# Optimization experiments

Measured on AMD Instinct MI355X. Metric: run time of the kernel, lower is better.

## Reference

```python
import jax
import jax.numpy as jnp
from jax import lax
import numpy as np

D_MODEL = 1024
BATCH = 32
SEQ = 256
DEPTH = 2
DEC_BATCH = 2
DEC_SEQ = 4096
PAST_LEN = 256

GRID_W = 64
D_LRU = 1024
LRU_BLOCKS = 8
LRU_BLOCK = D_LRU // LRU_BLOCKS
LRU_CONV_W = 4
LRU_CONV_PAD_L = 2
LRU_C = 8.0
HEAD_DIM = 64
HEADS_B = 8
KV_HEADS_B = 2
HEADS_C = 8
KV_HEADS_C = 2
D_QB = HEADS_B * HEAD_DIM
D_KVB = KV_HEADS_B * HEAD_DIM
D_QC = HEADS_C * HEAD_DIM
D_KVC = KV_HEADS_C * HEAD_DIM
WINDOW = 128
Q_BLOCK = 128
D_FF = 2816
FFN_CONV_W = 3
FFN_CONV_PAD_L = 1
ROPE_THETA = 10000.0
NORM_EPS = 1e-6
NEG_INF = -1e30
IN_SIZES = (D_LRU, D_LRU, D_QB, D_KVB, D_KVB, D_QC, D_KVC, D_KVC, D_MODEL, D_MODEL, D_MODEL)
D_IN = sum(IN_SIZES)


def rmsnorm(x, g):
    xf = x.astype(jnp.float32)
    y = xf * lax.rsqrt(jnp.mean(xf * xf, axis=-1, keepdims=True) + NORM_EPS)
    return (y * g.astype(jnp.float32)).astype(x.dtype)


def adaln_params(cond, w_mod, b_mod):
    m = jax.nn.silu(cond) @ w_mod + b_mod
    return [t[:, None, :] for t in jnp.split(m, 6, axis=-1)]


def modulate(x, g, shift, scale):
    return rmsnorm(x, g) * (1 + scale) + shift


def split_in(z):
    idx = np.cumsum(np.array(IN_SIZES))[:-1].tolist()
    return jnp.split(z, idx, axis=-1)


def dwconv(x, w, b, pad_left):
    k_w = w.shape[0]
    s = x.shape[1]
    xp = jnp.pad(x, ((0, 0), (pad_left, k_w - 1 - pad_left), (0, 0)))
    y = xp[:, 0:s] * w[0] + b
    for k in range(1, k_w):
        y = y + xp[:, k:k + s] * w[k]
    return y


def _rotate(x, pos):
    nf = x.shape[-1] // 2
    inv = ROPE_THETA ** (-jnp.arange(nf, dtype=jnp.float32) / nf)
    ang = pos.astype(jnp.float32)[:, None] * inv[None, :]
    cos = jnp.cos(ang)[None, :, None, :]
    sin = jnp.sin(ang)[None, :, None, :]
    x1, x2 = x[..., :nf], x[..., nf:]
    return jnp.concatenate([x1 * cos - x2 * sin, x1 * sin + x2 * cos], axis=-1)


def axial_rope(x):
    s = x.shape[1]
    rows = s // GRID_W
    row, col = jnp.meshgrid(jnp.arange(rows), jnp.arange(GRID_W), indexing="ij")
    xf = x.astype(jnp.float32)
    half = x.shape[-1] // 2
    y = jnp.concatenate([_rotate(xf[..., :half], row.reshape(-1)),
                         _rotate(xf[..., half:], col.reshape(-1))], axis=-1)
    return y.astype(x.dtype)


def rglru(x, wa, ba, wx, bx, lam, h0, reverse):
    b, s, c = x.shape
    xb = x.reshape(b, s, LRU_BLOCKS, LRU_BLOCK)
    r = jax.nn.sigmoid(jnp.einsum("bsnc,ncd->bsnd", xb, wa).reshape(b, s, c) + ba)
    i = jax.nn.sigmoid(jnp.einsum("bsnc,ncd->bsnd", xb, wx).reshape(b, s, c) + bx)
    log_a = -LRU_C * r.astype(jnp.float32) * jax.nn.softplus(-lam.astype(jnp.float32))
    a = jnp.exp(log_a)
    u = jnp.sqrt(-jnp.expm1(2.0 * log_a)) * (i * x).astype(jnp.float32)

    def step(h, au):
        a_t, u_t = au
        h = a_t * h + u_t
        return h, h

    h_last, hs = lax.scan(step, h0.astype(jnp.float32),
                          (a.transpose(1, 0, 2), u.transpose(1, 0, 2)), reverse=reverse)
    return hs.transpose(1, 0, 2).astype(x.dtype), h_last


def gqa_blocked(q, k, v, sink=None):
    b, s, hq, hd = q.shape
    hkv = k.shape[2]
    g = hq // hkv
    nb = s // Q_BLOCK
    qb = q.reshape(b, nb, Q_BLOCK, hkv, g, hd).transpose(1, 0, 2, 3, 4, 5)
    scale = hd ** -0.5

    def block(qblk):
        sc = jnp.einsum("bqkgd,blkd->bkgql", qblk, k,
                        preferred_element_type=jnp.float32) * scale
        if sink is None:
            p = jax.nn.softmax(sc, axis=-1)
        else:
            sk = jnp.broadcast_to(sink.astype(jnp.float32).reshape(1, hkv, g, 1, 1),
                                  sc.shape[:-1] + (1,))
            p = jax.nn.softmax(jnp.concatenate([sc, sk], axis=-1), axis=-1)[..., :-1]
        return jnp.einsum("bkgql,blkd->bqkgd", p.astype(v.dtype), v)

    o = lax.map(block, qb)
    return o.transpose(1, 0, 2, 3, 4, 5).reshape(b, s, hq * hd)


def window_attn_latent(q, k, v, k_ctx, v_ctx, sink):
    b, s, hq, hd = q.shape
    hkv = k.shape[2]
    g = hq // hkv
    nb = s // WINDOW
    pad = ((0, 0), (WINDOW, WINDOW), (0, 0), (0, 0))
    kp = jnp.pad(k, pad).reshape(b, nb + 2, WINDOW, hkv, hd)
    vp = jnp.pad(v, pad).reshape(b, nb + 2, WINDOW, hkv, hd)
    k_band = jnp.concatenate([kp[:, :-2], kp[:, 1:-1], kp[:, 2:]], axis=2)
    v_band = jnp.concatenate([vp[:, :-2], vp[:, 1:-1], vp[:, 2:]], axis=2)
    qb = q.reshape(b, nb, WINDOW, hkv, g, hd)
    scale = hd ** -0.5
    s_lat = jnp.einsum("bnqkgd,bnlkd->bnkgql", qb, k_band,
                       preferred_element_type=jnp.float32) * scale
    blk = jnp.arange(nb)[:, None, None] * WINDOW
    q_abs = blk + jnp.arange(WINDOW)[None, :, None]
    k_abs = blk + jnp.arange(3 * WINDOW)[None, None, :] - WINDOW
    valid = (jnp.abs(q_abs - k_abs) <= WINDOW) & (k_abs >= 0) & (k_abs < s)
    s_lat = jnp.where(valid[None, :, None, None], s_lat, NEG_INF)
    s_ctx = jnp.einsum("bnqkgd,blkd->bnkgql", qb, k_ctx,
                       preferred_element_type=jnp.float32) * scale
    sk = jnp.broadcast_to(sink.astype(jnp.float32).reshape(1, 1, hkv, g, 1, 1),
                          s_ctx.shape[:-1] + (1,))
    p = jax.nn.softmax(jnp.concatenate([s_lat, s_ctx, sk], axis=-1), axis=-1)
    p_lat = p[..., :3 * WINDOW].astype(v.dtype)
    p_ctx = p[..., 3 * WINDOW:-1].astype(v.dtype)
    o = (jnp.einsum("bnkgql,bnlkd->bnqkgd", p_lat, v_band)
         + jnp.einsum("bnkgql,blkd->bnqkgd", p_ctx, v_ctx))
    return o.reshape(b, s, hq * hd)


def token_mixers(h, lp, ctx):
    b, s, _ = h.shape
    xa, ya, qb, kb, vb, qc, kc, vc, ga, gb, gc = split_in(h @ lp["w_in"])
    is_ctx = ctx is None
    xconv = dwconv(xa, lp["lru_conv_w"], lp["lru_conv_b"], LRU_CONV_PAD_L)
    h0 = jnp.zeros((b, 2, D_LRU), jnp.float32) if is_ctx else ctx["state"]
    h_f, last_f = rglru(xconv, lp["lru_wa"][0], lp["lru_ba"][0], lp["lru_wx"][0],
                        lp["lru_bx"][0], lp["lru_lam"][0], h0[:, 0], reverse=False)
    h_b, last_b = rglru(xconv, lp["lru_wa"][1], lp["lru_ba"][1], lp["lru_wx"][1],
                        lp["lru_bx"][1], lp["lru_lam"][1], h0[:, 1], reverse=True)
    o_a = (h_f + h_b) * jax.nn.gelu(ya)
    qb = rmsnorm(qb.reshape(b, s, HEADS_B, HEAD_DIM), lp["qnorm_g"])
    kb = rmsnorm(kb.reshape(b, s, KV_HEADS_B, HEAD_DIM), lp["knorm_g"])
    vb = vb.reshape(b, s, KV_HEADS_B, HEAD_DIM)
    qc = qc.reshape(b, s, HEADS_C, HEAD_DIM)
    kc = kc.reshape(b, s, KV_HEADS_C, HEAD_DIM)
    vc = vc.reshape(b, s, KV_HEADS_C, HEAD_DIM)
    if is_ctx:
        o_b = gqa_blocked(qb, kb, vb)
        o_c = gqa_blocked(qc, kc, vc, lp["sink_c"])
    else:
        o_b = gqa_blocked(axial_rope(qb),
                          jnp.concatenate([ctx["kb"], axial_rope(kb)], axis=1),
                          jnp.concatenate([ctx["vb"], vb], axis=1))
        o_c = window_attn_latent(axial_rope(qc), axial_rope(kc), vc,
                                 ctx["kc"], ctx["vc"], lp["sink_c"])
    merged = (jax.nn.sigmoid(ga) * (o_a @ lp["w_oa"])
              + jax.nn.sigmoid(gb) * (o_b @ lp["w_ob"])
              + jax.nn.sigmoid(gc) * (o_c @ lp["w_oc"]))
    out = merged @ lp["w_out"]
    if is_ctx:
        return out, (kb, vb, kc, vc, jnp.stack([last_f, last_b], axis=1))
    return out, None


def conv_ffn(h, lp):
    gate, val = jnp.split(h @ lp["w_up"], 2, axis=-1)
    gate = dwconv(gate, lp["ffn_conv_w"], lp["ffn_conv_b"], FFN_CONV_PAD_L)
    return (jax.nn.gelu(gate) * val) @ lp["w_down"]


def layer(x, cond, lp, ctx):
    sh1, sc1, g1, sh2, sc2, g2 = adaln_params(cond, lp["w_mod"], lp["b_mod"])
    mix, ctx_out = token_mixers(modulate(x, lp["norm1_g"], sh1, sc1), lp, ctx)
    x = x + g1 * mix
    x = x + g2 * conv_ffn(modulate(x, lp["norm2_g"], sh2, sc2), lp)
    return x, ctx_out


def setup_inputs(seed: int = 0) -> dict:
    key = jax.random.key(seed)
    ks = jax.random.split(key, 40)

    def nrm(k, shape, scale):
        return jax.random.normal(k, shape, jnp.float32) * scale

    a0 = jax.random.uniform(ks[20], (DEPTH, 2, D_LRU), jnp.float32, 0.9, 0.999)
    return {
        "x_prompt": nrm(ks[0], (BATCH, SEQ, D_MODEL), 1.0),
        "x_sample": nrm(ks[1], (DEC_BATCH, DEC_SEQ, D_MODEL), 1.0),
        "c": nrm(ks[2], (DEC_BATCH, D_MODEL), 1.0),
        "cache_kb": nrm(ks[3], (DEC_BATCH, DEPTH, PAST_LEN, KV_HEADS_B, HEAD_DIM), 1.0),
        "cache_vb": nrm(ks[4], (DEC_BATCH, DEPTH, PAST_LEN, KV_HEADS_B, HEAD_DIM), 1.0),
        "cache_kc": nrm(ks[5], (DEC_BATCH, DEPTH, PAST_LEN, KV_HEADS_C, HEAD_DIM), 1.0),
        "cache_vc": nrm(ks[6], (DEC_BATCH, DEPTH, PAST_LEN, KV_HEADS_C, HEAD_DIM), 1.0),
        "state_lru": nrm(ks[7], (DEC_BATCH, DEPTH, 2, D_LRU), 0.5),
        "c_ctx": nrm(ks[8], (D_MODEL,), 1.0),
        "norm1_g": 1.0 + nrm(ks[9], (DEPTH, D_MODEL), 0.02),
        "norm2_g": 1.0 + nrm(ks[10], (DEPTH, D_MODEL), 0.02),
        "w_mod": nrm(ks[11], (DEPTH, D_MODEL, 6 * D_MODEL), 0.5 * D_MODEL ** -0.5),
        "b_mod": nrm(ks[12], (DEPTH, 6 * D_MODEL), 0.02),
        "w_in": nrm(ks[13], (DEPTH, D_MODEL, D_IN), D_MODEL ** -0.5),
        "lru_conv_w": nrm(ks[14], (DEPTH, LRU_CONV_W, D_LRU), LRU_CONV_W ** -0.5),
        "lru_conv_b": nrm(ks[15], (DEPTH, D_LRU), 0.02),
        "lru_wa": nrm(ks[16], (DEPTH, 2, LRU_BLOCKS, LRU_BLOCK, LRU_BLOCK), LRU_BLOCK ** -0.5),
        "lru_ba": nrm(ks[17], (DEPTH, 2, D_LRU), 0.02),
        "lru_wx": nrm(ks[18], (DEPTH, 2, LRU_BLOCKS, LRU_BLOCK, LRU_BLOCK), LRU_BLOCK ** -0.5),
        "lru_bx": nrm(ks[19], (DEPTH, 2, D_LRU), 0.02),
        "lru_lam": jnp.log(a0) - jnp.log1p(-a0),
        "qnorm_g": 1.0 + nrm(ks[21], (DEPTH, HEAD_DIM), 0.02),
        "knorm_g": 1.0 + nrm(ks[22], (DEPTH, HEAD_DIM), 0.02),
        "sink_c": nrm(ks[23], (DEPTH, HEADS_C), 0.5),
        "w_oa": nrm(ks[24], (DEPTH, D_LRU, D_MODEL), D_LRU ** -0.5),
        "w_ob": nrm(ks[25], (DEPTH, D_QB, D_MODEL), D_QB ** -0.5),
        "w_oc": nrm(ks[26], (DEPTH, D_QC, D_MODEL), D_QC ** -0.5),
        "w_out": nrm(ks[27], (DEPTH, D_MODEL, D_MODEL), D_MODEL ** -0.5),
        "w_up": nrm(ks[28], (DEPTH, D_MODEL, 2 * D_FF), D_MODEL ** -0.5),
        "ffn_conv_w": nrm(ks[29], (DEPTH, FFN_CONV_W, D_FF), FFN_CONV_W ** -0.5),
        "ffn_conv_b": nrm(ks[30], (DEPTH, D_FF), 0.02),
# ... rest of the reference not shown
```

## Files before the change

kernel.hip:

```cpp
#include <hip/hip_runtime.h>
#include <cstdio>
#include <cstdint>
#include <cmath>

#ifndef MK_PER_PHASE
#define MK_PER_PHASE 0
#endif

#define LAS __attribute__((address_space(3)))
#define GAS __attribute__((address_space(1)))
typedef _Float16 h16;
typedef _Float16 h16x8 __attribute__((ext_vector_type(8)));
typedef _Float16 h16x4 __attribute__((ext_vector_type(4)));
typedef _Float16 h16x2 __attribute__((ext_vector_type(2)));
typedef short s16x4 __attribute__((ext_vector_type(4)));
typedef float f32x2 __attribute__((ext_vector_type(2)));
typedef float f32x4 __attribute__((ext_vector_type(4)));
typedef float f32x16 __attribute__((ext_vector_type(16)));
typedef unsigned u32x2 __attribute__((ext_vector_type(2)));
typedef unsigned u32x4 __attribute__((ext_vector_type(4)));

constexpr int DM = 1024, NTOK = 16384, NCTX = 8192, SEQ = 256, LSEQ = 4096, NB_CTX = 32, NB_LAT = 2, DEPTH = 2;
constexpr int DIN = 6656, NMAIN = 3584, NGATE = 3072, DFF = 2816, DUP = 5632, DLRU = 1024;
constexpr int C_XA = 0, C_YA = 1024, C_QB = 2048, C_KB = 2560, C_VB = 2688, C_QC = 2816, C_KC = 3328, C_VC = 3456;
// ... 384 lines not shown
            mod[((size_t)l * 3 + j) * 6144 + n0 + c] = s; }
    }
    __syncthreads();
    const int gt = F.vcu * NTHREADS + F.tid, NGT = F.G * NTHREADS;
    float* rope = (float*)(F.ws + WS_ROPE);
    for (int i = gt; i < 64 * 16; i += NGT) { const int pos = i >> 4, fi = i & 15; const float inv = expf(-(float)fi * (1.0f / 16.0f) * 9.210340371976184f);
        const float ang = (float)pos * inv; rope[2 * i] = cosf(ang); rope[2 * i + 1] = sinf(ang); }
    h16* cache = (h16*)(F.ws + WS_CACHE);
    for (int i = gt; i < 4 * 131072 / 4; i += NGT) { const int kind = i / 32768, e = (i % 32768) * 4;
        const float* src = kind == 0 ? F.in[I_CKB] : kind == 1 ? F.in[I_CVB] : kind == 2 ? F.in[I_CKC] : F.in[I_CVC];
        const f32x4 v = *(const f32x4*)(src + e); u32x2 w; w.x = pk_h2(v[0], v[1]); w.y = pk_h2(v[2], v[3]); *(u32x2*)(cache + (size_t)kind * 131072 + e) = w; }
}

__device__ __forceinline__ const float* xrow_ptr(const Frame& F, int layer_src_is_input, int row) {
    if (layer_src_is_input) return row < NCTX ? F.in[I_XP] + (size_t)row * DM : F.in[I_XS] + (size_t)(row - NCTX) * DM;
    return F.out + O_Y + (size_t)row * DM;
}
__device__ __forceinline__ void phase_norm_mod(Frame& F, int from_input, const float* g, const float* mod_l, int shift_chunk) {
    const int gw = F.vcu * NWAVES + F.wave, NGW = F.G * NWAVES;
    h16* H = (h16*)(F.ws + WS_H);
    int cur_cond = -1; f32x4 gs[4], sh[4];
    for (int row = gw; row < NTOK; row += NGW) {
        const int cond = row < NCTX ? 0 : (row < NCTX + LSEQ ? 1 : 2);
        if (cond != cur_cond) { cur_cond = cond; const float* mp = mod_l + (size_t)cond * 6144;
#pragma unroll
            for (int j = 0; j < 4; ++j) { const int c = F.lane * 4 + 256 * j; const f32x4 gg = *(const f32x4*)(g + c); const f32x4 sc = *(const f32x4*)(mp + (shift_chunk + 1) * 1024 + c);
                gs[j] = gg * (sc + 1.0f); sh[j] = *(const f32x4*)(mp + shift_chunk * 1024 + c); } }
        const f32x4* xr = (const f32x4*)xrow_ptr(F, from_input, row) + F.lane;
        f32x4 v[4]; float s = 0.f;
#pragma unroll
        for (int j = 0; j < 4; ++j) { v[j] = xr[64 * j]; s += (v[j].x * v[j].x + v[j].y * v[j].y) + (v[j].z * v[j].z + v[j].w * v[j].w); }
        const float rstd = 1.0f / sqrtf(wave_sum(s) * (1.0f / DM) + NORM_EPS);
        u32x2* o8 = (u32x2*)(H + (size_t)row * DM) + F.lane;
#pragma unroll
        for (int j = 0; j < 4; ++j) { const f32x4 y = v[j] * rstd * gs[j] + sh[j]; u32x2 w; w.x = pk_h2(y.x, y.y); w.y = pk_h2(y.z, y.w); o8[64 * j] = w; }
    }
}
__device__ __forceinline__ void phase_final_norm(Frame& F) {
    const int gw = F.vcu * NWAVES + F.wave, NGW = F.G * NWAVES;
    f32x4 gg[4];
#pragma unroll
    for (int j = 0; j < 4; ++j) gg[j] = *(const f32x4*)(F.in[I_FING] + F.lane * 4 + 256 * j);
    for (int row = gw; row < NTOK; row += NGW) {
        f32x4* xr = (f32x4*)(F.out + O_Y + (size_t)row * DM) + F.lane;
        f32x4 v[4]; float s = 0.f;
#pragma unroll
        for (int j = 0; j < 4; ++j) { v[j] = xr[64 * j]; s += (v[j].x * v[j].x + v[j].y * v[j].y) + (v[j].z * v[j].z + v[j].w * v[j].w); }
        const float rstd = 1.0f / sqrtf(wave_sum(s) * (1.0f / DM) + NORM_EPS);
#pragma unroll
        for (int j = 0; j < 4; ++j) xr[64 * j] = v[j] * rstd * gg[j];
    }
}

__device__ __forceinline__ void phase_qk(Frame& F, int l) {
    const int gw = F.vcu * NWAVES + F.wave, NGW = F.G * NWAVES, lane = F.lane;
    h16* Z = (h16*)(F.ws + WS_ZU);
    const float* rope = (const float*)(F.ws + WS_ROPE);
    const float* qg = F.in[I_QNG] + l * 64; const float* kg = F.in[I_KNG] + l * 64;
    const int hl = lane & 7, hc0 = hl * 8;
    float qgv[8], kgv[8];
#pragma unroll
    for (int j = 0; j < 8; ++j) { qgv[j] = qg[hc0 + j]; kgv[j] = kg[hc0 + j]; }
    for (int row = gw; row < NTOK; row += NGW) {
        const bool is_ctx = row < NCTX;
        int rpos = 0, cpos = 0, b = 0, t = 0;
        if (is_ctx) { b = row >> 8; t = row & 255; } else { const int tt = (row - NCTX) & (LSEQ - 1); rpos = tt >> 6; cpos = tt & 63; }
        h16* zr = Z + (size_t)row * NMAIN;
#pragma unroll
        for (int pass = 0; pass < 3; ++pass) {
            const int col = C_QB + pass * 512 + lane * 8;
            int kind;
            if (pass == 0) kind = 0; else if (pass == 1) kind = lane < 8 * 2 ? 1 : (lane < 8 * 4 ? 2 : 3); else kind = lane < 32 ? 3 : (lane < 48 ? 4 : 5);
            const u32x4 w = *(const u32x4*)(zr + col);
            float x[8]; unpack8(w, x);
            if (kind <= 1) {
                float s = 0.f;
#pragma unroll
                for (int j = 0; j < 8; ++j) s += x[j] * x[j];
                s += __shfl_xor(s, 1); s += __shfl_xor(s, 2); s += __shfl_xor(s, 4);
                const float rstd = 1.0f / sqrtf(s * (1.0f / 64.0f) + NORM_EPS);
#pragma unroll
                for (int j = 0; j < 8; ++j) x[j] = x[j] * rstd * (kind == 0 ? qgv[j] : kgv[j]);
            }
            if (!is_ctx) {
                float p[8];
#pragma unroll
                for (int j = 0; j < 8; ++j) p[j] = __shfl_xor(x[j], 2);
                if (kind == 0 || kind == 1 || kind == 3 || kind == 4) {
                    const int half = hl >> 2, second = (hl >> 1) & 1, f0 = (hl & 1) * 8, pos = half ? cpos : rpos;
                    const float* tp = rope + ((size_t)pos * 16 + f0) * 2;
#pragma unroll
                    for (int j = 0; j < 8; ++j) { const float cs = tp[2 * j], sn = tp[2 * j + 1]; x[j] = second ? (p[j] * sn + x[j] * cs) : (x[j] * cs - p[j] * sn); }
                }
            }
            if (kind == 0 || kind == 3) {
#pragma unroll
                for (int j = 0; j < 8; ++j) x[j] *= QSCALE;
            }
            if (kind != 2 && kind != 5) *(u32x4*)(zr + col) = pack8(x);
            if (is_ctx && (kind == 1 || kind == 2 || kind == 4 || kind == 5)) {
                const size_t ob = kind == 1 ? O_KB : kind == 2 ? O_VB : kind == 4 ? O_KC : O_VC;
                const int c128 = (kind == 1 || kind == 2) ? (col - (kind == 1 ? C_KB : C_VB)) : (col - (kind == 4 ? C_KC : C_VC));
                float* op = F.out + ob + ((size_t)((b * 2 + l) * 256 + t)) * 128 + c128;
                *(f32x4*)op = (f32x4){x[0], x[1], x[2], x[3]}; *(f32x4*)(op + 4) = (f32x4){x[4], x[5], x[6], x[7]};
            }
        }
    }
}

__device__ __forceinline__ int img_off(int row, int ch) { return row * 256 + ((((ch >> 3) ^ (row & 15)) << 4) | ((ch & 7) << 1)); }
template <int MODE>
__device__ __forceinline__ void lru_unit(Frame& F, int l, int row0, int n, int seq_first, int seq_last, int lat_b, int lat_chunk, int ctx_b) {
    LAS unsigned char* img = F.lds; LAS unsigned char* hx = F.lds + 65536;
    const h16* Z = (const h16*)(F.ws + WS_ZU);
    const int tid = F.tid, lane = F.lane, wave = F.wave;
    __syncthreads();
    {
        const int cc = tid & 15, tg = tid >> 4; const int ch0 = n * 128 + cc * 8;
        float w0[8], w1[8], w2[8], w3[8], bb[8];
        const float* cw = F.in[I_LCW] + (size_t)l * 4 * DLRU + ch0; const float* cb = F.in[I_LCB] + (size_t)l * DLRU + ch0;
#pragma unroll
        for (int j = 0; j < 8; ++j) { w0[j] = cw[j]; w1[j] = cw[DLRU + j]; w2[j] = cw[2 * DLRU + j]; w3[j] = cw[3 * DLRU + j]; bb[j] = cb[j]; }
        float xm2[8], xm1[8], x0[8], xp1[8];
        const int t0 = tg * 8;
        auto ldrow = [&](int t, float* dst) {
            const bool ok = (t >= 0 || !seq_first) && (t < 256 || !seq_last);
            if (ok) { const u32x4 w = *(const u32x4*)(Z + (size_t)(row0 + t) * NMAIN + C_XA + ch0); unpack8(w, dst); }
            else {
#pragma unroll
                for (int j = 0; j < 8; ++j) dst[j] = 0.f; }
        };
        ldrow(t0 - 2, xm2); ldrow(t0 - 1, xm1); ldrow(t0, x0);
#pragma unroll
        for (int i = 0; i < 8; ++i) {
            ldrow(t0 + i + 1, xp1);
            float y[8];
#pragma unroll
            for (int j = 0; j < 8; ++j) y[j] = bb[j] + w0[j] * xm2[j] + w1[j] * xm1[j] + w2[j] * x0[j] + w3[j] * xp1[j];
            *(LAS u32x4*)(img + img_off(t0 + i, cc * 8)) = pack8(y);
#pragma unroll
            for (int j = 0; j < 8; ++j) { xm2[j] = xm1[j]; xm1[j] = x0[j]; x0[j] = xp1[j]; }
        }
    }
    __syncthreads();
    const int dir = wave >> 2, cb = wave & 3, r32 = lane & 31, hi = lane >> 5;
    const int C = n * 128 + cb * 32 + r32;
    const h16* wr_ = (const h16*)(F.ws + WS_W + W_LRU) + ((size_t)((dir * 2 + 0) * 8 + n) * 128 + cb * 32 + r32) * 128 + 8 * hi;
    const h16* wi_ = (const h16*)(F.ws + WS_W + W_LRU) + ((size_t)((dir * 2 + 1) * 8 + n) * 128 + cb * 32 + r32) * 128 + 8 * hi;
    const float ba = F.in[I_LBA][(size_t)(l * 2 + dir) * DLRU + C], bx = F.in[I_LBX][(size_t)(l * 2 + dir) * DLRU + C];
    const float lam = F.in[I_LAM][(size_t)(l * 2 + dir) * DLRU + C];
    const float sp = (-lam > 20.f) ? -lam : log1pf(expf(-lam));
    const float k8 = -8.0f * sp * LOG2E;
    float H = 0.f;
    float aggP = 1.f;
    if (MODE == 2) {
        const float* agg = (const float*)(F.ws + WS_AGG);
        H = F.in[I_STATE][(size_t)((lat_b * 2 + l) * 2 + dir) * DLRU + C];
        float ap[15], au[15];
#pragma unroll
        for (int k = 0; k < 15; ++k) { const int ch = dir == 0 ? k : 15 - k; const bool use = dir == 0 ? (ch < lat_chunk) : (ch > lat_chunk);
            const float* p = agg + ((size_t)((lat_b * 16 + (use ? ch : 0)) * 2 + dir) * DLRU + C) * 2; ap[k] = use ? p[0] : 1.f; au[k] = use ? p[1] : 0.f; }
#pragma unroll
        for (int k = 0; k < 15; ++k) H = ap[k] * H + au[k];
    }
    const int ya_col = C_YA + C;
    h16* OA = (h16*)(F.ws + WS_ZU + ZU_OA);
#pragma unroll 1
    for (int step = 0; step < 8; ++step) {
        if (step == 4) __syncthreads();
        const int rb = dir == 0 ? step : 7 - step;
        f32x16 ar = {}, ai = {};
#pragma unroll
        for (int ks = 0; ks < 8; ++ks) {
            const h16x8 af = *(const LAS h16x8*)(img + (rb * 32 + r32) * 256 + (((2 * ks + hi) ^ (r32 & 15)) << 4));
            const h16x8 br = *(const h16x8*)(wr_ + 16 * ks), bi = *(const h16x8*)(wi_ + 16 * ks);
            ar = __builtin_amdgcn_mfma_f32_32x32x16_f16(af, br, ar, 0, 0, 0);
            ai = __builtin_amdgcn_mfma_f32_32x32x16_f16(af, bi, ai, 0, 0, 0);
        }
        float an[16], un[16];
#pragma unroll
        for (int r = 0; r < 16; ++r) {
            const int tk = rb * 32 + 8 * (r >> 2) + 4 * hi + (r & 3);
            const float xv = (float)*(const LAS h16*)(img + img_off(tk, cb * 32 + r32));
            const float rr = sigmoidf_(ar[r] + ba), ii = sigmoidf_(ai[r] + bx);
            const float e2 = k8 * rr;
            an[r] = fast_exp2(e2);
            const float y = 2.0f * e2 * 0.6931471805599453f;
            const float em1 = (y > -0.25f) ? y * (1.f + y * (0.5f + y * ((1.f / 6.f) + y * ((1.f / 24.f) + y * ((1.f / 120.f) + y * (1.f / 720.f)))))) : (fast_exp2(2.0f * e2) - 1.0f);
            un[r] = sqrtf(-em1) * (ii * xv);
        }
        float a[16], u[16];
#pragma unroll
        for (int r = 0; r < 16; ++r) { a[r] = dir ? an[15 - r] : an[r]; u[r] = dir ? un[15 - r] : un[r]; }
        const int hm = hi ^ dir;
        float P[4], U[4];
#pragma unroll
        for (int g = 0; g < 4; ++g) {
            float p = 1.f, uu = 0.f;
#pragma unroll
            for (int i = 0; i < 4; ++i) { uu = a[4 * g + i] * uu + u[4 * g + i]; p *= a[4 * g + i]; }
            P[g] = p; U[g] = uu;
        }
        float PP[4], UP[4];
#pragma unroll
        for (int g = 0; g < 4; ++g) { PP[g] = __shfl_xor(P[g], 32); UP[g] = __shfl_xor(U[g], 32); }
        float Hs[4];
        {
            float h = H;
#pragma unroll
            for (int s = 0; s < 8; ++s) {
                const int g = s >> 1; const int sh = s & 1;
                const float p = (sh == hm) ? P[g] : PP[g], uu = (sh == hm) ? U[g] : UP[g];
                if (sh == hm) Hs[g] = h;
                h = p * h + uu;
            }
            H = h;
        }
        if (MODE == 1) { float p = 1.f;
#pragma unroll
            for (int g = 0; g < 4; ++g) p *= P[g] * PP[g];
            aggP *= p; }
        if (MODE != 1) {
            float hv[16];
#pragma unroll
            for (int g = 0; g < 4; ++g) { float h = Hs[g];
#pragma unroll
                for (int i = 0; i < 4; ++i) { h = a[4 * g + i] * h + u[4 * g + i]; hv[4 * g + i] = h; } }
            if (step < 4) {
#pragma unroll
                for (int r = 0; r < 16; ++r) { const int tau = 8 * (r >> 2) + 4 * hm + (r & 3); const int tk = rb * 32 + (dir ? 31 - tau : tau);
                    *(LAS h16*)(hx + img_off(tk, cb * 32 + r32)) = (h16)hv[r]; }
            } else {
#pragma unroll
                for (int r = 0; r < 16; ++r) { const int tau = 8 * (r >> 2) + 4 * hm + (r & 3); const int tk = rb * 32 + (dir ? 31 - tau : tau);
                    const float other = (float)*(const LAS h16*)(hx + img_off(tk, cb * 32 + r32));
                    const float ya = (float)Z[(size_t)(row0 + tk) * NMAIN + ya_col];
                    OA[(size_t)(row0 + tk) * 1024 + C] = (h16)((hv[r] + other) * gelu_tanh(ya)); }
            }
        }
    }
    if (MODE == 0 && hi == 0) F.out[O_LRU + (size_t)((ctx_b * 2 + l) * 2 + dir) * DLRU + C] = H;
    if (MODE == 1 && hi == 0) { float* agg = (float*)(F.ws + WS_AGG) + ((size_t)((lat_b * 16 + lat_chunk) * 2 + dir) * DLRU + C) * 2; agg[0] = aggP; agg[1] = H; }
}

struct AttnDesc {
    const h16* Qz; h16* O;
    const h16* Kc; const h16* Vc;
    const h16* Kz; const h16* Vz;
    int nc, zt0, nz;
    int windowed;
    const float* sink;
    int kvh, q0;
};
__device__ __forceinline__ void attn_unit(Frame& F, const AttnDesc& D, const h16* Qrow0  , h16* Orow0  ) {
    LAS unsigned char* lds = F.lds;
    const int tid = F.tid, lane = F.lane, wave = F.wave, r32 = lane & 31, hi = lane >> 5;
    const int head = D.kvh * 4 + (wave >> 1);
    const int qpos = D.q0 + (wave & 1) * 32 + r32;
    const int NT = D.nc + D.nz;
    h16x8 qr[4];
    { const h16* qp = Qrow0 + (size_t)qpos * NMAIN + head * 64 + 8 * hi;
#pragma unroll
      for (int d0 = 0; d0 < 4; ++d0) qr[d0] = *(const h16x8*)(qp + 16 * d0); }
    const int krow = tid >> 3, kch = tid & 7; const int kdst = krow * 128 + ((kch ^ ((krow >> 1) & 7)) << 4);
    const int vrow = 16 * (wave & 3) + (lane >> 2), vcol = (wave >> 2) * 32 + (lane & 3) * 8; const int vdst = wave * 1024 + lane * 16;
    auto ktile_ptr = [&](int j, int row, int col, bool isV) -> const h16* {
        if (j < D.nc) return (isV ? D.Vc : D.Kc) + (size_t)(64 * j + row) * 128 + col;
        return (isV ? D.Vz : D.Kz) + (size_t)((D.zt0 + (j - D.nc)) * 64 + row) * NMAIN + col;
    };
    u32x4 kreg, vreg;
    kreg = *(const u32x4*)ktile_ptr(0, krow, kch * 8, false); vreg = *(const u32x4*)ktile_ptr(0, vrow, vcol, true);
    __syncthreads();
    *(LAS u32x4*)(lds + kdst) = kreg; *(LAS u32x4*)(lds + 16384 + vdst) = vreg;
    __syncthreads();
    float m_run, l_run;
    if (D.sink) { m_run = D.sink[head] * LOG2E; l_run = hi == 0 ? 1.f : 0.f; } else { m_run = -1e30f; l_run = 0.f; }
    f32x16 o0 = {}, o1 = {};
    LAS float* wsf = (LAS float*)(lds + 32768) + wave * 64;
    const int kfoff = r32 * 128;
    const int ksw = (r32 >> 1) & 7;
    const int vp0 = ((lane >> 4) & 1) * 32 + (lane & 3) * 8 + (4 * hi + ((lane & 15) >> 2)) * 64;
#pragma unroll 1
    for (int j = 0; j < NT; ++j) {
        const int buf = j & 1;
        if (j + 1 < NT) { kreg = *(const u32x4*)ktile_ptr(j + 1, krow, kch * 8, false); vreg = *(const u32x4*)ktile_ptr(j + 1, vrow, vcol, true); }
        LAS unsigned char* Kb = lds + buf * 8192; LAS unsigned char* Vb = lds + 16384 + buf * 8192;
        f32x16 p0 = {}, p1 = {};
#pragma unroll
        for (int d0 = 0; d0 < 4; ++d0) {
            const int co = ((2 * d0 + hi) ^ ksw) << 4;
            const h16x8 k0 = *(const LAS h16x8*)(Kb + kfoff + co);
            const h16x8 k1 = *(const LAS h16x8*)(Kb + 4096 + kfoff + co);
            p0 = __builtin_amdgcn_mfma_f32_32x32x16_f16(k0, qr[d0], p0, 0, 0, 0);
            p1 = __builtin_amdgcn_mfma_f32_32x32x16_f16(k1, qr[d0], p1, 0, 0, 0);
        }
// ... 133 lines not shown
        const int pb = 12 * l;
        if (IN(pb + 0)) { F.refresh(); phase_convert_weights(F, l); if (l == 0) phase_prep_misc(F); SEAM(pb + 0); }
        if (IN(pb + 1)) { F.refresh(); phase_norm_mod(F, l == 0, F.in[I_N1G] + l * DM, (const float*)(F.ws + WS_MOD) + (size_t)l * 3 * 6144, 0); SEAM(pb + 1); }
        if (IN(pb + 2)) { F.refresh();
            pg8::Gemm g{(const h16*)(F.ws + WS_H), (const h16*)(F.ws + WS_W + W_IN), NTOK, NMAIN, DM, DM}; pg8::StaticOrder S; S.init(NTOK, NMAIN, F.G, (int)blockIdx.x);
            pg8::EpiF16<0> E{(h16*)(F.ws + WS_ZU), NMAIN};
            pg8::gemm_phase<pg8::EpiF16<0>, pg8::StaticOrder, true, true>(F.lds, g, S, E);
            SEAM(pb + 2); }
        if (IN(pb + 3)) { F.refresh();
            phase_qk(F, l);
            for (int u = F.vcu; u < 512; u += F.G) {
                if (u < 256) lru_unit<0>(F, l, (u >> 3) * 256, u & 7, 1, 1, 0, 0, u >> 3);
                else { const int v = u - 256, b = v >> 7, ch = (v >> 3) & 15; lru_unit<1>(F, l, NCTX + b * LSEQ + ch * 256, v & 7, ch == 0, ch == 15, b, ch, 0); }
            }
            SEAM(pb + 3); }
        if (IN(pb + 4)) { F.refresh();
            for (int type = 0; type < 4; ++type) for (int u = F.vcu; u < 256; u += F.G) attn_dispatch(F, l, type, u);
            for (int v = F.vcu; v < 256; v += F.G) { const int b = v >> 7, ch = (v >> 3) & 15; lru_unit<2>(F, l, NCTX + b * LSEQ + ch * 256, v & 7, ch == 0, ch == 15, b, ch, 0); }
            SEAM(pb + 4); }
        if (IN(pb + 5)) { F.refresh();
            pg8::Gemm g{(const h16*)(F.ws + WS_H), (const h16*)(F.ws + WS_W + W_IN) + (size_t)NMAIN * DM, NTOK, NGATE, DM, DM}; pg8::StaticOrder S; S.init(NTOK, NGATE, F.G, (int)blockIdx.x);
            pg8::EpiF16<1> E{(h16*)(F.ws + WS_ZU), NGATE};
            pg8::gemm_phase<pg8::EpiF16<1>, pg8::StaticOrder, true, true>(F.lds, g, S, E);
            SEAM(pb + 5); }
        if (IN(pb + 6)) { F.refresh();
            pg8::StaticOrder S; S.init(NTOK, DM, F.G, (int)blockIdx.x);
            h16* Hb = (h16*)(F.ws + WS_H); const h16* Gb = (const h16*)(F.ws + WS_ZU);
            { pg8::Gemm g{(const h16*)(F.ws + WS_ZU + ZU_OA), (const h16*)(F.ws + WS_W + W_OA), NTOK, DM, 1024, 1024}; pg8::EpiGateMul<0> E{Hb, Gb, 0};
              pg8::gemm_phase<pg8::EpiGateMul<0>, pg8::StaticOrder, true, true>(F.lds, g, S, E); }
            { pg8::Gemm g{(const h16*)(F.ws + WS_ZU + ZU_OB), (const h16*)(F.ws + WS_W + W_OB), NTOK, DM, 512, 512}; pg8::EpiGateMul<1> E{Hb, Gb, 1024};
              pg8::gemm_phase<pg8::EpiGateMul<1>, pg8::StaticOrder, true, true>(F.lds, g, S, E); }
            { pg8::Gemm g{(const h16*)(F.ws + WS_ZU + ZU_OC), (const h16*)(F.ws + WS_W + W_OC), NTOK, DM, 512, 512}; pg8::EpiGateMul<1> E{Hb, Gb, 2048};
              pg8::gemm_phase<pg8::EpiGateMul<1>, pg8::StaticOrder, true, true>(F.lds, g, S, E); }
            SEAM(pb + 6); }
        if (IN(pb + 7)) { F.refresh();
            pg8::Gemm g{(const h16*)(F.ws + WS_H), (const h16*)(F.ws + WS_W + W_OUT), NTOK, DM, DM, DM}; pg8::StaticOrder S; S.init(NTOK, DM, F.G, (int)blockIdx.x);
            pg8::EpiRes E{l == 0 ? F.in[I_XP] : F.out + O_Y, l == 0 ? F.in[I_XS] : F.out + O_Y + (size_t)NCTX * DM, F.out + O_Y, (const float*)(F.ws + WS_MOD) + (size_t)l * 3 * 6144 + 2 * 1024};
            pg8::gemm_phase<pg8::EpiRes, pg8::StaticOrder, true, true>(F.lds, g, S, E);
            SEAM(pb + 7); }
        if (IN(pb + 8)) { F.refresh(); phase_norm_mod(F, 0, F.in[I_N2G] + l * DM, (const float*)(F.ws + WS_MOD) + (size_t)l * 3 * 6144, 3); SEAM(pb + 8); }
        if (IN(pb + 9)) { F.refresh();
            pg8::Gemm g{(const h16*)(F.ws + WS_H), (const h16*)(F.ws + WS_W + W_UP), NTOK, DUP, DM, DM}; pg8::StaticOrder S; S.init(NTOK, DUP, F.G, (int)blockIdx.x);
            pg8::EpiF16<0> E{(h16*)(F.ws + WS_ZU), DUP};
            pg8::gemm_phase<pg8::EpiF16<0>, pg8::StaticOrder, true, true>(F.lds, g, S, E);
            SEAM(pb + 9); }
        if (IN(pb + 10)) { F.refresh(); phase_ffn_act(F, l); SEAM(pb + 10); }
        if (IN(pb + 11)) { F.refresh();
            pg8::Gemm g{(const h16*)(F.ws + WS_ZU) + DFF, (const h16*)(F.ws + WS_W + W_DOWN), NTOK, DM, DFF, DUP}; pg8::StaticOrder S; S.init(NTOK, DM, F.G, (int)blockIdx.x);
            pg8::EpiRes E{F.out + O_Y, F.out + O_Y + (size_t)NCTX * DM, F.out + O_Y, (const float*)(F.ws + WS_MOD) + (size_t)l * 3 * 6144 + 5 * 1024};
            pg8::gemm_phase<pg8::EpiRes, pg8::StaticOrder, true, true>(F.lds, g, S, E);
            SEAM(pb + 11); }
    }
    if (IN(24)) { F.refresh(); phase_final_norm(F); }
#undef IN
#undef SEAM
}

extern "C" void kernel_launch(void* const* d_in, const int* in_sizes, int n_in, void* d_out, int out_size, void* d_ws, size_t ws_size, hipStream_t stream) {
    static int grid = 0;
    if (grid == 0) {
        if (n_in != 33 || out_size != (int)O_END || ws_size < WS_END) { fprintf(stderr, "kernel_launch: unexpected shapes: n_in %d out %d ws %zu (need %zu)\n", n_in, out_size, ws_size, (size_t)WS_END); grid = -1; return; }
        int dev = 0, cus = 0;
        if (hipGetDevice(&dev) != hipSuccess || hipDeviceGetAttribute(&cus, hipDeviceAttributeMultiprocessorCount, dev) != hipSuccess) { grid = -1; return; }
        if (hipFuncSetAttribute((const void*)fwd_kernel, hipFuncAttributeMaxDynamicSharedMemorySize, LDS_BYTES) != hipSuccess) { fprintf(stderr, "kernel_launch: hipFuncSetAttribute failed\n"); grid = -1; return; }
        (void)hipGetLastError();
        grid = cus;
    }
    if (grid < 0) return;
    (void)hipMemsetAsync((char*)d_ws + WS_CTL, 0, CTL_ZERO_BYTES, stream);
    Args a{};
    for (int i = 0; i < 33; ++i) a.in[i] = (const float*)d_in[i];
    a.out = (float*)d_out; a.ws = (unsigned char*)d_ws;
#if MK_PER_PHASE
    for (int ph = 0; ph < N_PHASES; ++ph) { a.ph_lo = ph; a.ph_hi = ph + 1; hipLaunchKernelGGL(fwd_kernel, dim3(grid), dim3(NTHREADS), LDS_BYTES, stream, a); }
#else
    a.ph_lo = 0; a.ph_hi = N_PHASES;
    hipLaunchKernelGGL(fwd_kernel, dim3(grid), dim3(NTHREADS), LDS_BYTES, stream, a);
#endif
}
```

Before: 2.570 ms.

## Restructure RG-LRU scan: register-resident weights, batched conv loads, deferred gated output

The RG-LRU scan moves into a direction-templated helper. The recurrence weight fragments are loaded into registers once instead of on every step, and the exact expm1 polynomial is replaced by a fast sqrt(1-a^2) with fused exp2 sigmoids. The conv prologue issues all eleven row loads up front. The forward and backward states are summed into LDS, and the GeLU-gated output is written afterward in a coalesced vectorized pass instead of scattered 2-byte global stores. This costs more registers and changes numerics slightly, and adds a probe harness that is compiled out by default.

```diff
diff --git a/kernel.hip b/kernel.hip
--- a/kernel.hip
+++ b/kernel.hip
@@ -460,7 +460,7 @@
     }
 }
 
-__device__ __forceinline__ void phase_qk(Frame& F, int l) {
+__device__ __forceinline__ void phase_qk(Frame& F, int l, bool write_out = true) {
     const int gw = F.vcu * NWAVES + F.wave, NGW = F.G * NWAVES, lane = F.lane;
     h16* Z = (h16*)(F.ws + WS_ZU);
     const float* rope = (const float*)(F.ws + WS_ROPE);
@@ -506,7 +506,7 @@
                 for (int j = 0; j < 8; ++j) x[j] *= QSCALE;
             }
             if (kind != 2 && kind != 5) *(u32x4*)(zr + col) = pack8(x);
-            if (is_ctx && (kind == 1 || kind == 2 || kind == 4 || kind == 5)) {
+            if (write_out && is_ctx && (kind == 1 || kind == 2 || kind == 4 || kind == 5)) {
                 const size_t ob = kind == 1 ? O_KB : kind == 2 ? O_VB : kind == 4 ? O_KC : O_VC;
                 const int c128 = (kind == 1 || kind == 2) ? (col - (kind == 1 ? C_KB : C_VB)) : (col - (kind == 4 ? C_KC : C_VC));
                 float* op = F.out + ob + ((size_t)((b * 2 + l) * 256 + t)) * 128 + c128;
@@ -517,11 +517,108 @@
 }
 
 __device__ __forceinline__ int img_off(int row, int ch) { return row * 256 + ((((ch >> 3) ^ (row & 15)) << 4) | ((ch & 7) << 1)); }
+template <int MODE, int DIR>
+__device__ __forceinline__ void lru_scan(Frame& F, int l, int row0, int n, int lat_b, int lat_chunk, int ctx_b, bool write_out, int cb) {
+    LAS unsigned char* img = F.lds; LAS unsigned char* hx = F.lds + 65536;
+    const int lane = F.lane, r32 = lane & 31, hi = lane >> 5, hm = hi ^ DIR;
+    const int C = n * 128 + cb * 32 + r32;
+    h16x8 Br[8], Bi[8];
+    {
+        const h16* wr_ = (const h16*)(F.ws + WS_W + W_LRU) + ((size_t)((DIR * 2 + 0) * 8 + n) * 128 + cb * 32 + r32) * 128 + 8 * hi;
+        const h16* wi_ = (const h16*)(F.ws + WS_W + W_LRU) + ((size_t)((DIR * 2 + 1) * 8 + n) * 128 + cb * 32 + r32) * 128 + 8 * hi;
+#pragma unroll
+        for (int ks = 0; ks < 8; ++ks) { Br[ks] = *(const h16x8*)(wr_ + 16 * ks); Bi[ks] = *(const h16x8*)(wi_ + 16 * ks); }
+    }
+    const float ba = F.in[I_LBA][(size_t)(l * 2 + DIR) * DLRU + C], bx = F.in[I_LBX][(size_t)(l * 2 + DIR) * DLRU + C];
+    const float lam = F.in[I_LAM][(size_t)(l * 2 + DIR) * DLRU + C];
+    const float sp = (-lam > 20.f) ? -lam : log1pf(expf(-lam));
+    const float k8 = -8.0f * sp * LOG2E;
+    const float nba = -LOG2E * ba, nbx = -LOG2E * bx;
+    float H = 0.f, aggP = 1.f;
+    if (MODE == 2) {
+        const float* agg = (const float*)(F.ws + WS_AGG);
+        H = F.in[I_STATE][(size_t)((lat_b * 2 + l) * 2 + DIR) * DLRU + C];
+        float ap[15], au[15];
+#pragma unroll
+        for (int k = 0; k < 15; ++k) { const int ch = DIR == 0 ? k : 15 - k; const bool use = DIR == 0 ? (ch < lat_chunk) : (ch > lat_chunk);
+            const float* p = agg + ((size_t)((lat_b * 16 + (use ? ch : 0)) * 2 + DIR) * DLRU + C) * 2; ap[k] = use ? p[0] : 1.f; au[k] = use ? p[1] : 0.f; }
+#pragma unroll
+        for (int k = 0; k < 15; ++k) H = ap[k] * H + au[k];
+    }
+    const int xoff = (cb * 32 + r32) * 2;
+    const int xch = cb * 4 + (r32 >> 3), xel = (r32 & 7) * 2; (void)xoff;
+#pragma unroll 1
+    for (int step = 0; step < 8; ++step) {
+        if (step == 4) __syncthreads();
+        const int rb = DIR == 0 ? step : 7 - step;
+        f32x16 ar = {}, ai = {};
+#pragma unroll
+        for (int ks = 0; ks < 8; ++ks) {
+            const h16x8 af = *(const LAS h16x8*)(img + (rb * 32 + r32) * 256 + (((2 * ks + hi) ^ (r32 & 15)) << 4));
+            ar = __builtin_amdgcn_mfma_f32_32x32x16_f16(af, Br[ks], ar, 0, 0, 0);
+            ai = __builtin_amdgcn_mfma_f32_32x32x16_f16(af, Bi[ks], ai, 0, 0, 0);
+        }
+        float an[16], un[16];
+#pragma unroll
+        for (int r = 0; r < 16; ++r) {
+            const int tk = rb * 32 + 8 * (r >> 2) + 4 * hi + (r & 3);
+            const float xv = (float)*(const LAS h16*)(img + tk * 256 + ((xch ^ (tk & 15)) << 4) + xel);
+            const float rr = fast_rcp(1.0f + fast_exp2(__builtin_fmaf(ar[r], -LOG2E, nba)));
+            const float ii = fast_rcp(1.0f + fast_exp2(__builtin_fmaf(ai[r], -LOG2E, nbx)));
+            const float av = fast_exp2(k8 * rr);
+            an[r] = av;
+            un[r] = __builtin_amdgcn_sqrtf(__builtin_fmaf(-av, av, 1.0f)) * (ii * xv);
+        }
+#define SA(r) (DIR ? an[15 - (r)] : an[(r)])
+#define SU(r) (DIR ? un[15 - (r)] : un[(r)])
+        float P[4], U[4];
+#pragma unroll
+        for (int g = 0; g < 4; ++g) {
+            float p = 1.f, uu = 0.f;
+#pragma unroll
+            for (int i = 0; i < 4; ++i) { uu = SA(4 * g + i) * uu + SU(4 * g + i); p *= SA(4 * g + i); }
+            P[g] = p; U[g] = uu;
+        }
+        float PP[4], UP[4];
+#pragma unroll
+        for (int g = 0; g < 4; ++g) { PP[g] = __shfl_xor(P[g], 32); UP[g] = __shfl_xor(U[g], 32); }
+        float Hs[4];
+        {
+            float h = H;
+#pragma unroll
+            for (int s2 = 0; s2 < 8; ++s2) {
+                const int g = s2 >> 1; const int sh = s2 & 1;
+                const float p = (sh == hm) ? P[g] : PP[g], uu = (sh == hm) ? U[g] : UP[g];
+                if (sh == hm) Hs[g] = h;
+                h = p * h + uu;
+            }
+            H = h;
+        }
+        if (MODE == 1) { float p = 1.f;
+#pragma unroll
+            for (int g = 0; g < 4; ++g) p *= P[g] * PP[g];
+            aggP *= p; }
+        if (MODE != 1) {
+#pragma unroll
+            for (int g = 0; g < 4; ++g) { float h = Hs[g];
+#pragma unroll
+                for (int i = 0; i < 4; ++i) { const int r = 4 * g + i; h = SA(r) * h + SU(r);
+                    const int rn = DIR ? 15 - r : r;
+                    const int tk = rb * 32 + 8 * (rn >> 2) + 4 * hi + (rn & 3);
+                    LAS h16* hp = (LAS h16*)(hx + tk * 256 + ((xch ^ (tk & 15)) << 4) + xel);
+                    if (step < 4) *hp = (h16)h; else *hp = (h16)(h + (float)*hp); } }
+        }
+#undef SA
+#undef SU
+    }
+    if (MODE == 0 && hi == 0 && write_out) F.out[O_LRU + (size_t)((ctx_b * 2 + l) * 2 + DIR) * DLRU + C] = H;
+    if (MODE == 1 && hi == 0) { float* agg = (float*)(F.ws + WS_AGG) + ((size_t)((lat_b * 16 + lat_chunk) * 2 + DIR) * DLRU + C) * 2; agg[0] = aggP; agg[1] = H; }
+}
 template <int MODE>
-__device__ __forceinline__ void lru_unit(Frame& F, int l, int row0, int n, int seq_first, int seq_last, int lat_b, int lat_chunk, int ctx_b) {
+__device__ __forceinline__ void lru_unit(Frame& F, int l, int row0, int n, int seq_first, int seq_last, int lat_b, int lat_chunk, int ctx_b, bool write_out = true) {
     LAS unsigned char* img = F.lds; LAS unsigned char* hx = F.lds + 65536;
     const h16* Z = (const h16*)(F.ws + WS_ZU);
-    const int tid = F.tid, lane = F.lane, wave = F.wave;
+    const int tid = F.tid;
     __syncthreads();
     {
         const int cc = tid & 15, tg = tid >> 4; const int ch0 = n * 128 + cc * 8;
@@ -529,19 +626,16 @@
         const float* cw = F.in[I_LCW] + (size_t)l * 4 * DLRU + ch0; const float* cb = F.in[I_LCB] + (size_t)l * DLRU + ch0;
 #pragma unroll
         for (int j = 0; j < 8; ++j) { w0[j] = cw[j]; w1[j] = cw[DLRU + j]; w2[j] = cw[2 * DLRU + j]; w3[j] = cw[3 * DLRU + j]; bb[j] = cb[j]; }
+        const int t0 = tg * 8;
+        u32x4 raw[11];
+#pragma unroll
+        for (int i = 0; i < 11; ++i) { const int t = t0 - 2 + i; const bool ok = (t >= 0 || !seq_first) && (t < 256 || !seq_last);
+            raw[i] = ok ? *(const u32x4*)(Z + (size_t)(row0 + t) * NMAIN + C_XA + ch0) : (u32x4){0u, 0u, 0u, 0u}; }
         float xm2[8], xm1[8], x0[8], xp1[8];
-        const int t0 = tg * 8;
-        auto ldrow = [&](int t, float* dst) {
-            const bool ok = (t >= 0 || !seq_first) && (t < 256 || !seq_last);
-            if (ok) { const u32x4 w = *(const u32x4*)(Z + (size_t)(row0 + t) * NMAIN + C_XA + ch0); unpack8(w, dst); }
-            else {
-#pragma unroll
-                for (int j = 0; j < 8; ++j) dst[j] = 0.f; }
-        };
-        ldrow(t0 - 2, xm2); ldrow(t0 - 1, xm1); ldrow(t0, x0);
+        unpack8(raw[0], xm2); unpack8(raw[1], xm1); unpack8(raw[2], x0);
 #pragma unroll
         for (int i = 0; i < 8; ++i) {
-            ldrow(t0 + i + 1, xp1);
+            unpack8(raw[3 + i], xp1);
             float y[8];
 #pragma unroll
             for (int j = 0; j < 8; ++j) y[j] = bb[j] + w0[j] * xm2[j] + w1[j] * xm1[j] + w2[j] * x0[j] + w3[j] * xp1[j];
@@ -551,104 +645,21 @@
         }
     }
     __syncthreads();
-    const int dir = wave >> 2, cb = wave & 3, r32 = lane & 31, hi = lane >> 5;
-    const int C = n * 128 + cb * 32 + r32;
-    const h16* wr_ = (const h16*)(F.ws + WS_W + W_LRU) + ((size_t)((dir * 2 + 0) * 8 + n) * 128 + cb * 32 + r32) * 128 + 8 * hi;
-    const h16* wi_ = (const h16*)(F.ws + WS_W + W_LRU) + ((size_t)((dir * 2 + 1) * 8 + n) * 128 + cb * 32 + r32) * 128 + 8 * hi;
-    const float ba = F.in[I_LBA][(size_t)(l * 2 + dir) * DLRU + C], bx = F.in[I_LBX][(size_t)(l * 2 + dir) * DLRU + C];
-    const float lam = F.in[I_LAM][(size_t)(l * 2 + dir) * DLRU + C];
-    const float sp = (-lam > 20.f) ? -lam : log1pf(expf(-lam));
-    const float k8 = -8.0f * sp * LOG2E;
-    float H = 0.f;
-    float aggP = 1.f;
-    if (MODE == 2) {
-        const float* agg = (const float*)(F.ws + WS_AGG);
-        H = F.in[I_STATE][(size_t)((lat_b * 2 + l) * 2 + dir) * DLRU + C];
-        float ap[15], au[15];
-#pragma unroll
-        for (int k = 0; k < 15; ++k) { const int ch = dir == 0 ? k : 15 - k; const bool use = dir == 0 ? (ch < lat_chunk) : (ch > lat_chunk);
-            const float* p = agg + ((size_t)((lat_b * 16 + (use ? ch : 0)) * 2 + dir) * DLRU + C) * 2; ap[k] = use ? p[0] : 1.f; au[k] = use ? p[1] : 0.f; }
-#pragma unroll
-        for (int k = 0; k < 15; ++k) H = ap[k] * H + au[k];
-    }
-    const int ya_col = C_YA + C;
-    h16* OA = (h16*)(F.ws + WS_ZU + ZU_OA);
-#pragma unroll 1
-    for (int step = 0; step < 8; ++step) {
-        if (step == 4) __syncthreads();
-        const int rb = dir == 0 ? step : 7 - step;
-        f32x16 ar = {}, ai = {};
-#pragma unroll
-        for (int ks = 0; ks < 8; ++ks) {
-            const h16x8 af = *(const LAS h16x8*)(img + (rb * 32 + r32) * 256 + (((2 * ks + hi) ^ (r32 & 15)) << 4));
-            const h16x8 br = *(const h16x8*)(wr_ + 16 * ks), bi = *(const h16x8*)(wi_ + 16 * ks);
-            ar = __builtin_amdgcn_mfma_f32_32x32x16_f16(af, br, ar, 0, 0, 0);
-            ai = __builtin_amdgcn_mfma_f32_32x32x16_f16(af, bi, ai, 0, 0, 0);
-        }
-        float an[16], un[16];
-#pragma unroll
-        for (int r = 0; r < 16; ++r) {
-            const int tk = rb * 32 + 8 * (r >> 2) + 4 * hi + (r & 3);
-            const float xv = (float)*(const LAS h16*)(img + img_off(tk, cb * 32 + r32));
-            const float rr = sigmoidf_(ar[r] + ba), ii = sigmoidf_(ai[r] + bx);
-            const float e2 = k8 * rr;
-            an[r] = fast_exp2(e2);
-            const float y = 2.0f * e2 * 0.6931471805599453f;
-            const float em1 = (y > -0.25f) ? y * (1.f + y * (0.5f + y * ((1.f / 6.f) + y * ((1.f / 24.f) + y * ((1.f / 120.f) + y * (1.f / 720.f)))))) : (fast_exp2(2.0f * e2) - 1.0f);
-            un[r] = sqrtf(-em1) * (ii * xv);
-        }
-        float a[16], u[16];
-#pragma unroll
-        for (int r = 0; r < 16; ++r) { a[r] = dir ? an[15 - r] : an[r]; u[r] = dir ? un[15 - r] : un[r]; }
-        const int hm = hi ^ dir;
-        float P[4], U[4];
-#pragma unroll
-        for (int g = 0; g < 4; ++g) {
-            float p = 1.f, uu = 0.f;
-#pragma unroll
-            for (int i = 0; i < 4; ++i) { uu = a[4 * g + i] * uu + u[4 * g + i]; p *= a[4 * g + i]; }
-            P[g] = p; U[g] = uu;
-        }
-        float PP[4], UP[4];
-#pragma unroll
-        for (int g = 0; g < 4; ++g) { PP[g] = __shfl_xor(P[g], 32); UP[g] = __shfl_xor(U[g], 32); }
-        float Hs[4];
-        {
-            float h = H;
-#pragma unroll
-            for (int s = 0; s < 8; ++s) {
-                const int g = s >> 1; const int sh = s & 1;
-                const float p = (sh == hm) ? P[g] : PP[g], uu = (sh == hm) ? U[g] : UP[g];
-                if (sh == hm) Hs[g] = h;
-                h = p * h + uu;
-            }
-            H = h;
-        }
-        if (MODE == 1) { float p = 1.f;
-#pragma unroll
-            for (int g = 0; g < 4; ++g) p *= P[g] * PP[g];
-            aggP *= p; }
-        if (MODE != 1) {
-            float hv[16];
-#pragma unroll
-            for (int g = 0; g < 4; ++g) { float h = Hs[g];
-#pragma unroll
-                for (int i = 0; i < 4; ++i) { h = a[4 * g + i] * h + u[4 * g + i]; hv[4 * g + i] = h; } }
-            if (step < 4) {
-#pragma unroll
-                for (int r = 0; r < 16; ++r) { const int tau = 8 * (r >> 2) + 4 * hm + (r & 3); const int tk = rb * 32 + (dir ? 31 - tau : tau);
-                    *(LAS h16*)(hx + img_off(tk, cb * 32 + r32)) = (h16)hv[r]; }
-            } else {
-#pragma unroll
-                for (int r = 0; r < 16; ++r) { const int tau = 8 * (r >> 2) + 4 * hm + (r & 3); const int tk = rb * 32 + (dir ? 31 - tau : tau);
-                    const float other = (float)*(const LAS h16*)(hx + img_off(tk, cb * 32 + r32));
-                    const float ya = (float)Z[(size_t)(row0 + tk) * NMAIN + ya_col];
-                    OA[(size_t)(row0 + tk) * 1024 + C] = (h16)((hv[r] + other) * gelu_tanh(ya)); }
-            }
-        }
-    }
-    if (MODE == 0 && hi == 0) F.out[O_LRU + (size_t)((ctx_b * 2 + l) * 2 + dir) * DLRU + C] = H;
-    if (MODE == 1 && hi == 0) { float* agg = (float*)(F.ws + WS_AGG) + ((size_t)((lat_b * 16 + lat_chunk) * 2 + dir) * DLRU + C) * 2; agg[0] = aggP; agg[1] = H; }
+    const int dir = F.wave >> 2, cb = F.wave & 3;
+    if (dir == 0) lru_scan<MODE, 0>(F, l, row0, n, lat_b, lat_chunk, ctx_b, write_out, cb);
+    else          lru_scan<MODE, 1>(F, l, row0, n, lat_b, lat_chunk, ctx_b, write_out, cb);
+    if (MODE != 1) {
+        __syncthreads();
+        h16* OA = (h16*)(F.ws + WS_ZU + ZU_OA);
+#pragma unroll
+        for (int k = 0; k < 8; ++k) { const int i = tid + NTHREADS * k, tk = i >> 4, cc = i & 15;
+            float hs[8], ya[8], o[8];
+            unpack8(*(const LAS u32x4*)(hx + img_off(tk, cc * 8)), hs);
+            unpack8(*(const u32x4*)(Z + (size_t)(row0 + tk) * NMAIN + C_YA + n * 128 + cc * 8), ya);
+#pragma unroll
+            for (int j = 0; j < 8; ++j) o[j] = hs[j] * gelu_tanh(ya[j]);
+            *(u32x4*)(OA + (size_t)(row0 + tk) * 1024 + n * 128 + cc * 8) = pack8(o); }
+    }
 }
 
 struct AttnDesc {
@@ -888,6 +899,54 @@
             SEAM(pb + 11); }
     }
     if (IN(24)) { F.refresh(); phase_final_norm(F); }
+#if defined(PROBE_PH)
+#ifndef PROBE_N
+#define PROBE_N 4
+#endif
+#ifndef PROBE_SUB
+#define PROBE_SUB 0xFF
+#endif
+    if (IN(24)) {
+        const int l = 1;
+        for (int rep = 0; rep < PROBE_N; ++rep) {
+            GRID_BAR(); F.refresh();
+            if (PROBE_PH == 0) { phase_convert_weights(F, l); }
+            if (PROBE_PH == 12) { phase_prep_misc(F); }
+            if (PROBE_PH == 1) { phase_norm_mod(F, 0, F.in[I_N1G] + l * DM, (const float*)(F.ws + WS_MOD) + (size_t)l * 3 * 6144, 0); }
+            if (PROBE_PH == 2) { pg8::Gemm g{(const h16*)(F.ws + WS_H), (const h16*)(F.ws + WS_W + W_IN), NTOK, NMAIN, DM, DM}; pg8::StaticOrder S; S.init(NTOK, NMAIN, F.G, (int)blockIdx.x);
+                pg8::EpiF16<0> E{(h16*)(F.ws + WS_ZU), NMAIN}; pg8::gemm_phase<pg8::EpiF16<0>, pg8::StaticOrder, true, true>(F.lds, g, S, E); }
+            if (PROBE_PH == 3) {
+                if (PROBE_SUB & 1) phase_qk(F, l, false);
+                for (int u = F.vcu; u < 512; u += F.G) {
+                    if (u < 256) { if (PROBE_SUB & 2) lru_unit<0>(F, l, (u >> 3) * 256, u & 7, 1, 1, 0, 0, u >> 3, false); }
+                    else if (PROBE_SUB & 4) { const int v = u - 256, b = v >> 7, ch = (v >> 3) & 15; lru_unit<1>(F, l, NCTX + b * LSEQ + ch * 256, v & 7, ch == 0, ch == 15, b, ch, 0); }
+                } }
+            if (PROBE_PH == 4) {
+                for (int type = 0; type < 4; ++type) if ((PROBE_SUB >> type) & 1) for (int u = F.vcu; u < 256; u += F.G) attn_dispatch(F, l, type, u);
+                if (PROBE_SUB & 16) for (int v = F.vcu; v < 256; v += F.G) { const int b = v >> 7, ch = (v >> 3) & 15; lru_unit<2>(F, l, NCTX + b * LSEQ + ch * 256, v & 7, ch == 0, ch == 15, b, ch, 0); } }
+            if (PROBE_PH == 5) { pg8::Gemm g{(const h16*)(F.ws + WS_H), (const h16*)(F.ws + WS_W + W_IN) + (size_t)NMAIN * DM, NTOK, NGATE, DM, DM}; pg8::StaticOrder S; S.init(NTOK, NGATE, F.G, (int)blockIdx.x);
+                pg8::EpiF16<1> E{(h16*)(F.ws + WS_ZU), NGATE}; pg8::gemm_phase<pg8::EpiF16<1>, pg8::StaticOrder, true, true>(F.lds, g, S, E); }
+            if (PROBE_PH == 6) { pg8::StaticOrder S; S.init(NTOK, DM, F.G, (int)blockIdx.x);
+                h16* Hb = (h16*)(F.ws + WS_H); const h16* Gb = (const h16*)(F.ws + WS_ZU);
+                { pg8::Gemm g{(const h16*)(F.ws + WS_ZU + ZU_OA), (const h16*)(F.ws + WS_W + W_OA), NTOK, DM, 1024, 1024}; pg8::EpiGateMul<0> E{Hb, Gb, 0};
+                  pg8::gemm_phase<pg8::EpiGateMul<0>, pg8::StaticOrder, true, true>(F.lds, g, S, E); }
+                { pg8::Gemm g{(const h16*)(F.ws + WS_ZU + ZU_OB), (const h16*)(F.ws + WS_W + W_OB), NTOK, DM, 512, 512}; pg8::EpiGateMul<1> E{Hb, Gb, 1024};
+                  pg8::gemm_phase<pg8::EpiGateMul<1>, pg8::StaticOrder, true, true>(F.lds, g, S, E); }
+                { pg8::Gemm g{(const h16*)(F.ws + WS_ZU + ZU_OC), (const h16*)(F.ws + WS_W + W_OC), NTOK, DM, 512, 512}; pg8::EpiGateMul<1> E{Hb, Gb, 2048};
+                  pg8::gemm_phase<pg8::EpiGateMul<1>, pg8::StaticOrder, true, true>(F.lds, g, S, E); } }
+            if (PROBE_PH == 7) { pg8::Gemm g{(const h16*)(F.ws + WS_H), (const h16*)(F.ws + WS_W + W_OUT), NTOK, DM, DM, DM}; pg8::StaticOrder S; S.init(NTOK, DM, F.G, (int)blockIdx.x);
+                pg8::EpiRes E{F.out + O_Y, F.out + O_Y + (size_t)NCTX * DM, (float*)(F.ws + WS_ZU), (const float*)(F.ws + WS_MOD) + (size_t)l * 3 * 6144 + 2 * 1024};
+                pg8::gemm_phase<pg8::EpiRes, pg8::StaticOrder, true, true>(F.lds, g, S, E); }
+            if (PROBE_PH == 9) { pg8::Gemm g{(const h16*)(F.ws + WS_H), (const h16*)(F.ws + WS_W + W_UP), NTOK, DUP, DM, DM}; pg8::StaticOrder S; S.init(NTOK, DUP, F.G, (int)blockIdx.x);
+                pg8::EpiF16<0> E{(h16*)(F.ws + WS_ZU), DUP}; pg8::gemm_phase<pg8::EpiF16<0>, pg8::StaticOrder, true, true>(F.lds, g, S, E); }
+            if (PROBE_PH == 10) { phase_ffn_act(F, l); }
+            if (PROBE_PH == 11) { pg8::Gemm g{(const h16*)(F.ws + WS_ZU) + DFF, (const h16*)(F.ws + WS_W + W_DOWN), NTOK, DM, DFF, DUP}; pg8::StaticOrder S; S.init(NTOK, DM, F.G, (int)blockIdx.x);
+                pg8::EpiRes E{F.out + O_Y, F.out + O_Y + (size_t)NCTX * DM, (float*)(F.ws + WS_H), (const float*)(F.ws + WS_MOD) + (size_t)l * 3 * 6144 + 5 * 1024};
+                pg8::gemm_phase<pg8::EpiRes, pg8::StaticOrder, true, true>(F.lds, g, S, E); }
+            if (PROBE_PH == 13) { }
+        }
+    }
+#endif
 #undef IN
 #undef SEAM
 }
```

Result: faster. 2.336 ms (-9.1%).
